# Optimization experiments

Measured on AMD Instinct MI355X. Metric: run time of the kernel, lower is better.

Reference implementation:

```python
import math
import jax
import jax.numpy as jnp
from jax import lax

D_MODEL = 1024
BATCH = 16
SEQ = 4096
DEPTH = 2

MEM_LEN = 256
N_EVEN = (DEPTH + 1) // 2
N_ODD = DEPTH // 2
NORM_EPS = 1e-6

RW_HEAD_DIM = 64
RW_DIM = D_MODEL // 2
RW_HEADS = RW_DIM // RW_HEAD_DIM
RW_DECAY_RANK = 64
RW_A_RANK = 64
RW_GATE_RANK = 128
RW_GN_EPS = 64e-5
RW_PROJ = 3 * RW_DIM + RW_DECAY_RANK + RW_A_RANK + RW_GATE_RANK

SSD_HEAD_DIM = 64
SSD_DIM = D_MODEL // 2
SSD_HEADS = SSD_DIM // SSD_HEAD_DIM
SSD_GROUPS = 2
SSD_STATE = 128
SSD_CONV = 3
SSD_CHUNK = 128
SSD_CONV_DIM = SSD_DIM + 2 * SSD_GROUPS * SSD_STATE
SSD_PROJ = SSD_DIM + SSD_CONV_DIM + SSD_HEADS

AB_PROJ = RW_PROJ + SSD_PROJ
AB_OUT = RW_DIM + SSD_DIM

HG_HEADS = 8
HG_KEY_DIM = 128
HG_VAL_DIM = D_MODEL // HG_HEADS
HG_KEY_WIDTH = HG_HEADS * HG_KEY_DIM
HG_VAL_WIDTH = HG_HEADS * HG_VAL_DIM
HG_CHUNK = 64
HG_PROJ = 3 * HG_KEY_WIDTH + 2 * HG_VAL_WIDTH

XA_HEADS = 4
XA_HEAD_DIM = D_MODEL // XA_HEADS
FFN_DIM = ((8 * D_MODEL + 3 * 256 - 1) // (3 * 256)) * 256


def rms_norm(x, gain):
    xf = x.astype(jnp.float32)
    y = xf * lax.rsqrt(jnp.mean(xf * xf, axis=-1, keepdims=True) + NORM_EPS)
    return (y * gain.astype(jnp.float32)).astype(x.dtype)


def flip_time(z):
    return jnp.flip(z, axis=1)


def centred_shift(z):
    prev = jnp.pad(z[:, :-1], ((0, 0), (1, 0), (0, 0)))
    nxt = jnp.pad(z[:, 1:], ((0, 0), (0, 1), (0, 0)))
    return 0.5 * (prev + nxt)


def centred_depthwise_conv(u, w, b):
    out = lax.conv_general_dilated(
        u, w[:, None, :].astype(u.dtype), window_strides=(1,),
        padding=[(SSD_CONV // 2, SSD_CONV // 2)],
        dimension_numbers=('NWC', 'WIO', 'NWC'), feature_group_count=u.shape[-1])
    return out + b.astype(u.dtype)


def rwkv7_scan(r, w, k, v, kk, a):
    nb, _, nh, n = r.shape

    def step(state, inp):
        r_t, w_t, k_t, v_t, kk_t, a_t = inp
        sa = jnp.einsum('bhvk,bhk->bhv', state, -kk_t)
        state = (state * w_t[:, :, None, :]
                 + sa[..., None] * (kk_t * a_t)[:, :, None, :]
                 + v_t[..., None] * k_t[:, :, None, :])
        return state, jnp.einsum('bhvk,bhk->bhv', state, r_t)

    xs = tuple(jnp.moveaxis(z, 1, 0) for z in (r, w, k, v, kk, a))
    _, out = lax.scan(step, jnp.zeros((nb, nh, n, n), jnp.float32), xs)
    return jnp.moveaxis(out, 0, 1)


def rwkv7_branch(p, w0, w2, a0, a2, g2, k_k, k_a, r_k, gn_w, gn_b):
    nb, t, _ = p.shape
    o1, o2, o3 = RW_DIM, 2 * RW_DIM, 3 * RW_DIM
    o4 = o3 + RW_DECAY_RANK
    o5 = o4 + RW_A_RANK
    r, k, v = p[..., :o1], p[..., o1:o2], p[..., o2:o3]
    wd, ad, gd = p[..., o3:o4], p[..., o4:o5], p[..., o5:]

    def heads(z):
        return z.reshape(nb, t, RW_HEADS, RW_HEAD_DIM)

    a = jax.nn.sigmoid(a0 + ad @ a2)
    g = jax.nn.sigmoid(gd) @ g2
    kk = heads(k * k_k)
    kk = kk / jnp.maximum(jnp.linalg.norm(kk, axis=-1, keepdims=True), 1e-12)
    k = k * (1.0 + (a - 1.0) * k_a)
    w_lora = jnp.tanh(wd)

    def decay(d):
        w = -jax.nn.softplus(-(w0[d] + w_lora @ w2[d])) - 0.5
        return heads(jnp.exp(-jnp.exp(w)))

    rh, kh, vh, ah = heads(r), heads(k), heads(v), heads(a)
    o_fwd = rwkv7_scan(rh, decay(0), kh, vh, kk, ah)
    o_bwd = flip_time(rwkv7_scan(flip_time(rh), flip_time(decay(1)), flip_time(kh),
                                 flip_time(vh), flip_time(kk), flip_time(ah)))
    o = o_fwd + o_bwd
    mu = jnp.mean(o, axis=-1, keepdims=True)
    var = jnp.mean(jnp.square(o - mu), axis=-1, keepdims=True)
    o = (o - mu) * lax.rsqrt(var + RW_GN_EPS)
    o = o * gn_w.reshape(RW_HEADS, RW_HEAD_DIM) + gn_b.reshape(RW_HEADS, RW_HEAD_DIM)
    o = o + jnp.sum(rh * kh * r_k, axis=-1, keepdims=True) * vh
    return o.reshape(nb, t, RW_DIM) * g


def ssd_chunked(xs, dt, a, bm, cm):
    nb, t = xs.shape[0], xs.shape[1]
    nc, L = t // SSD_CHUNK, SSD_CHUNK
    J = SSD_HEADS // SSD_GROUPS
    xdt = (xs * dt[..., None]).reshape(nb, nc, L, SSD_GROUPS, J, SSD_HEAD_DIM)
    la = (dt * a).reshape(nb, nc, L, SSD_GROUPS, J).transpose(0, 3, 4, 1, 2)
    bc = bm.reshape(nb, nc, L, SSD_GROUPS, SSD_STATE)
    cc = cm.reshape(nb, nc, L, SSD_GROUPS, SSD_STATE)
    cum = jnp.cumsum(la, axis=-1)
    tri = jnp.tril(jnp.ones((L, L), bool))
    decay = jnp.exp(jnp.where(tri, cum[..., :, None] - cum[..., None, :], -jnp.inf))
    scores = jnp.einsum('bclgn,bcsgn->bgcls', cc, bc)
    y_diag = jnp.einsum('bgjcls,bcsgjp->bclgjp', scores[:, :, None] * decay, xdt)
    states = jnp.einsum('bclgn,bgjcl,bclgjp->bcgjpn', bc, jnp.exp(cum[..., -1:] - cum), xdt)
    tot = jnp.pad(cum[..., -1], ((0, 0), (0, 0), (0, 0), (1, 0)))
    ctot = jnp.cumsum(tot, axis=-1)
    tri_c = jnp.tril(jnp.ones((nc + 1, nc + 1), bool))
    decay_c = jnp.exp(jnp.where(tri_c, ctot[..., :, None] - ctot[..., None, :], -jnp.inf))
    states = jnp.concatenate([jnp.zeros_like(states[:, :1]), states], axis=1)
    carried = jnp.einsum('bgjzc,bcgjpn->bzgjpn', decay_c, states)[:, :-1]
    y_off = jnp.einsum('bclgn,bcgjpn,bgjcl->bclgjp', cc, carried, jnp.exp(cum))
    return (y_diag + y_off).reshape(nb, t, SSD_HEADS, SSD_HEAD_DIM)


def ssd_branch(p, conv_w, conv_b, dt_bias, a_log, d_skip, norm_w):
    nb, t, _ = p.shape
    gn = SSD_GROUPS * SSD_STATE
    z = p[..., :SSD_DIM].astype(jnp.float32)
    xbc = p[..., SSD_DIM:SSD_DIM + SSD_CONV_DIM]
    dt_raw = p[..., SSD_DIM + SSD_CONV_DIM:].astype(jnp.float32)
    xbc = jax.nn.silu(centred_depthwise_conv(xbc, conv_w, conv_b)).astype(jnp.float32)
    xs = xbc[..., :SSD_DIM].reshape(nb, t, SSD_HEADS, SSD_HEAD_DIM)
    bm = xbc[..., SSD_DIM:SSD_DIM + gn].reshape(nb, t, SSD_GROUPS, SSD_STATE)
    cm = xbc[..., SSD_DIM + gn:].reshape(nb, t, SSD_GROUPS, SSD_STATE)
    dt_f = jax.nn.softplus(dt_raw + dt_bias[0])
    dt_b = jax.nn.softplus(dt_raw + dt_bias[1])
    y_f = ssd_chunked(xs, dt_f, -jnp.exp(a_log[0]), bm, cm)
    y_b = flip_time(ssd_chunked(flip_time(xs), flip_time(dt_b), -jnp.exp(a_log[1]),
                                flip_time(bm), flip_time(cm)))
    y = y_f + y_b + d_skip[:, None] * xs
    y = (y.reshape(nb, t, SSD_DIM) * jax.nn.silu(z)).reshape(nb, t, SSD_GROUPS, SSD_DIM // SSD_GROUPS)
    y = y * lax.rsqrt(jnp.mean(y * y, axis=-1, keepdims=True) + NORM_EPS)
    return y.reshape(nb, t, SSD_DIM) * norm_w


def rwkv_ssd_mixer(h, w_in, w_out, rw_mu, rw_w0, rw_w2, rw_a0, rw_a2, rw_g2, rw_k_k, rw_k_a,
                   rw_r_k, rw_gn_w, rw_gn_b, ssd_conv_w, ssd_conv_b, ssd_dt_bias, ssd_a_log,
                   ssd_d, ssd_norm_w):
    p = h @ w_in
    p_rw = p[..., :RW_PROJ].astype(jnp.float32)
    p_rw = p_rw + rw_mu * (centred_shift(p_rw) - p_rw)
    o_rw = rwkv7_branch(p_rw, rw_w0, rw_w2, rw_a0, rw_a2, rw_g2, rw_k_k, rw_k_a, rw_r_k,
                        rw_gn_w, rw_gn_b)
    o_ssd = ssd_branch(p[..., RW_PROJ:], ssd_conv_w, ssd_conv_b, ssd_dt_bias, ssd_a_log,
                       ssd_d, ssd_norm_w)
    o = jnp.concatenate([o_rw, o_ssd], axis=-1).astype(h.dtype)
    return o @ w_out


def gla_chunked(q, k, v, log_f):
    nb, t, nh, dk = q.shape
    dv = v.shape[-1]
    nc, L = t // HG_CHUNK, HG_CHUNK

    def to_chunks(z):
        return z.reshape(nb, nc, L, nh, z.shape[-1]).transpose(1, 0, 3, 2, 4)

    tri = jnp.tril(jnp.ones((L, L), bool))[..., None]

    def step(state, inp):
        qc, kc, vc, gc = inp
        bcum = jnp.cumsum(gc, axis=2)
        decay = jnp.exp(jnp.where(tri, bcum[:, :, :, None, :] - bcum[:, :, None, :, :], -jnp.inf))
        attn = jnp.einsum('bhld,bhlsd,bhsd->bhls', qc, decay, kc)
        out = (jnp.einsum('bhls,bhsv->bhlv', attn, vc)
               + jnp.einsum('bhld,bhdv->bhlv', qc * jnp.exp(bcum), state))
        last = bcum[:, :, -1:, :]
        state = (state * jnp.exp(bcum[:, :, -1, :])[..., None]
                 + jnp.einsum('bhsd,bhsv->bhdv', kc * jnp.exp(last - bcum), vc))
        return state, out

    xs = (to_chunks(q), to_chunks(k), to_chunks(v), to_chunks(log_f))
    _, out = lax.scan(step, jnp.zeros((nb, nh, dk, dv), jnp.float32), xs)
    return out.transpose(1, 0, 3, 2, 4).reshape(nb, t, nh, dv)


def hgrn2_mixer(h, w_in, w_out, norm_w, lb):
    nb, t, _ = h.shape
    kw, vw = HG_KEY_WIDTH, HG_VAL_WIDTH
    p = (h @ w_in).astype(jnp.float32)
    q, f_fwd, f_bwd = p[..., :kw], p[..., kw:2 * kw], p[..., 2 * kw:3 * kw]
    i, g = p[..., 3 * kw:3 * kw + vw], p[..., 3 * kw + vw:]

    def kheads(z):
        return z.reshape(nb, t, HG_HEADS, HG_KEY_DIM)

    def gates(f_raw):
        f = lb + (1.0 - lb) * jax.nn.sigmoid(f_raw)
        return kheads(1.0 - f), kheads(jnp.log(f))

    k_f, lf_f = gates(f_fwd)
    k_b, lf_b = gates(f_bwd)
    qh = kheads(q)
    ih = i.reshape(nb, t, HG_HEADS, HG_VAL_DIM)
    o = (gla_chunked(qh, k_f, ih, lf_f)
         + flip_time(gla_chunked(flip_time(qh), flip_time(k_b), flip_time(ih), flip_time(lf_b))))
    o = o * lax.rsqrt(jnp.mean(o * o, axis=-1, keepdims=True) + NORM_EPS)
    o = o * norm_w.reshape(HG_HEADS, HG_VAL_DIM)
    o = o.reshape(nb, t, vw) * jax.nn.silu(g)
    return o.astype(h.dtype) @ w_out


def memory_cross_attention(h, m, wq, wkv, wo):
    nb, t, _ = h.shape
    nm = m.shape[1]
# ... rest of the reference not shown
```

## Files before the change

### kernel.hip

```cpp
#include <hip/hip_runtime.h>
#include <hip/hip_cooperative_groups.h>
#include <cstdio>
#include <cstdint>
namespace cg = cooperative_groups;

#ifndef MK_COOP
#define MK_COOP 1
#endif

#define LAS __attribute__((address_space(3)))
typedef unsigned short bf16_t;
typedef short bf16x8 __attribute__((ext_vector_type(8)));
typedef float f32x4 __attribute__((ext_vector_type(4)));
typedef float f32x2 __attribute__((ext_vector_type(2)));
typedef unsigned u32x4 __attribute__((ext_vector_type(4)));
typedef unsigned u32x2 __attribute__((ext_vector_type(2)));

constexpr int NB = 16, SEQ = 4096, T = NB * SEQ, D = 1024;
constexpr int ABPAD = 3584, ABP = 3336;
constexpr int HGP = 5120;
constexpr int FFN = 2816;
constexpr int NPHASE = 23;

constexpr size_t MiB = 1u << 20;
constexpr size_t WS_WAB = 1 * MiB, WS_WABO = 8 * MiB, WS_WHG = 10 * MiB, WS_WHGO = 20 * MiB, WS_WQ = 22 * MiB, WS_WKV = 26 * MiB, WS_WO = 34 * MiB,
                 WS_WF1 = 38 * MiB, WS_WF2 = 60 * MiB, WS_G2T = 71 * MiB, WS_MEMN = 72 * MiB, WS_KMEM = 88 * MiB, WS_VT = 104 * MiB,
                 WS_PS = 120 * MiB, WS_H = 128 * MiB, WS_P = 256 * MiB, WS_PATT = 384 * MiB, WS_OMIX0 = 704 * MiB, WS_OMIX1 = 896 * MiB, WS_END = 1024 * MiB;
constexpr size_t DO_STATES = 0, DO_G = 128 * MiB, DO_SG = 192 * MiB, DO_BONUS = 208 * MiB, DO_TOT = 210 * MiB;

constexpr int LDS_BYTES = 163840;
constexpr int XLDS_OFF = 131072;

typedef __bf16 bf16x2_t __attribute__((ext_vector_type(2)));
__device__ __forceinline__ unsigned pk2(float lo, float hi) { const f32x2 v = {lo, hi}; return __builtin_bit_cast(unsigned, __builtin_convertvector(v, bf16x2_t)); }
__device__ __forceinline__ unsigned f2bf(float f) { return pk2(f, 0.f) & 0xffffu; }
__device__ __forceinline__ float bf2f(unsigned short b) { return __builtin_bit_cast(float, (unsigned)b << 16); }
__device__ __forceinline__ float bflo(unsigned u) { return __builtin_bit_cast(float, u << 16); }
__device__ __forceinline__ float bfhi(unsigned u) { return __builtin_bit_cast(float, u & 0xffff0000u); }
__device__ __forceinline__ float frcp(float x) { return __builtin_amdgcn_rcpf(x); }
__device__ __forceinline__ float sigmoidf_(float x) { return frcp(1.0f + __expf(-x)); }
__device__ __forceinline__ float siluf_(float x) { return x * frcp(1.0f + __expf(-x)); }
__device__ __forceinline__ float wave_sum(float v) {
#pragma unroll
    for (int o = 1; o < 64; o <<= 1) v += __shfl_xor(v, o);
    return v;
}
template <int CTRL> __device__ __forceinline__ float dppf(float x) { return __builtin_bit_cast(float, __builtin_amdgcn_mov_dpp(__builtin_bit_cast(int, x), CTRL, 0xf, 0xf, true)); }
__device__ __forceinline__ float sum8(float v) { v += dppf<0xB1>(v); v += dppf<0x4E>(v); v += dppf<0x141>(v); return v; }
#define LDS_WAIT() asm volatile("s_waitcnt lgkmcnt(0)" ::: "memory")

namespace pg8 {
constexpr int BM = 256, BK = 64, HALF = 128, HTB = HALF * BK * 2, STAGE_BYTES = 8 * HTB, NXCD = 8, WGM = 8;
__host__ __device__ __forceinline__ int lds_byte(int r, int c) { const int st = (r >> 4) * 2 + (c >> 5), rr = r & 15, cc = c & 31, ob = rr * 64 + cc * 2; return st * 1024 + (ob ^ (((ob >> 9) & 1) << 5)); }
__host__ __device__ __forceinline__ void stage_rc(int b, int& R, int& C) { const int st = b / 1024, sb = b % 1024, swz = sb ^ (((sb >> 9) & 1) << 5); R = (st >> 1) * 16 + swz / 64; C = (st & 1) * 32 + (swz % 64) / 2; }
__host__ __device__ __forceinline__ int perm32(int rho) { const int n = rho >> 4, i = rho & 15; return 8 * (i >> 2) + 4 * n + (i & 3); }

struct Unit { int pm, pn, z; };
struct Gemm {
    const bf16_t* A; const bf16_t* Bt; int lda, ldb, K, nM, nN, nZ, zdiv; long sAo, sAi, sBo, sBi, sCo, sCi;
    __device__ __forceinline__ long offA(const Unit& u) const { return (long)(u.z / zdiv) * sAo + (long)(u.z % zdiv) * sAi + (long)u.pm * BM * lda; }
    __device__ __forceinline__ long offB(const Unit& u) const { return (long)(u.z / zdiv) * sBo + (long)(u.z % zdiv) * sBi + (long)u.pn * BM * ldb; }
    __device__ __forceinline__ long offC(const Unit& u) const { return (long)(u.z / zdiv) * sCo + (long)(u.z % zdiv) * sCi; }
};
__device__ __forceinline__ Gemm make_gemm(const bf16_t* A, const bf16_t* Bt, int M, int N, int K, int lda, int ldb) {
    Gemm g; g.A = A; g.Bt = Bt; g.lda = lda; g.ldb = ldb; g.K = K; g.nM = M / BM; g.nN = N / BM; g.nZ = 1; g.zdiv = 1; g.sAo = g.sAi = g.sBo = g.sBi = g.sCo = g.sCi = 0; return g;
}
struct Order {
    int nM, nN, nwg, total, G, c;
    __device__ __forceinline__ void init(const Gemm& g, int G_, int c_) { nM = g.nM; nN = g.nN; nwg = nM * nN; total = nwg * g.nZ; G = G_; c = c_; }
    __device__ __forceinline__ bool next(int i, Unit& u) const {
        const long L = (long)i * G + c; if (L >= total) return false;
        u.z = (int)(L / nwg); int wgid = (int)(L % nwg);
        { const int q = nwg / NXCD, r = nwg % NXCD, xcd = wgid % NXCD, off = wgid / NXCD; wgid = (xcd < r ? xcd * (q + 1) : r * (q + 1) + (xcd - r) * q) + off; }
        const int nig = WGM * nN, gid = wgid / nig, fm = gid * WGM, gsz = (nM - fm) < WGM ? (nM - fm) : WGM;
        u.pm = fm + ((wgid % nig) % gsz); u.pn = (wgid % nig) / gsz; return true;
    }
};

__device__ __forceinline__ unsigned cvt_pk_bf16(float lo, float hi) { return pk2(lo, hi); }

__device__ __forceinline__ void row_scales(const float* PS, int rowbase, int fq, float (&rs)[2][4]) {
#pragma unroll
    for (int ai = 0; ai < 2; ++ai)
#pragma unroll
        for (int m = 0; m < 4; ++m) { const f32x4 p = *(const f32x4*)(PS + (size_t)(rowbase + ai * HALF + m * 16) * 16 + fq * 4);
            float s = (p[0] + p[1]) + (p[2] + p[3]); s += __shfl_xor(s, 16); s += __shfl_xor(s, 32); rs[ai][m] = rsqrtf(s * (1.f / 1024.f) + 1e-6f); }
}
__device__ __forceinline__ void row_scales_lds(const LAS float* PSL, int rloc  , int fq, float (&rs)[2][4]) {
// ... 64 lines not shown
        const int col0 = u.pn * BM + wc * 32 + 4 * fq;
#pragma unroll
        for (int ai = 0; ai < 2; ++ai)
#pragma unroll
            for (int m = 0; m < 4; ++m) { const int row = u.pm * BM + ai * HALF + wr * 64 + m * 16 + fr; const size_t off = (size_t)row * ldc + col0; float ss = 0.f;
#pragma unroll
                for (int bj = 0; bj < 2; ++bj)
#pragma unroll
                    for (int n = 0; n < 2; ++n) { const f32x4 bs = *(const f32x4*)(base + off + bj * HALF + n * 16); const f32x4 o = bs + acc[ai][bj][m][n]; *(f32x4*)(out + off + bj * HALF + n * 16) = o;
                        ss += (o[0] * o[0] + o[1] * o[1]) + (o[2] * o[2] + o[3] * o[3]);
                        u32x2 w; w.x = cvt_pk_bf16(o[0], o[1]); w.y = cvt_pk_bf16(o[2], o[3]); *(u32x2*)(HB + off + bj * HALF + n * 16) = w; }
                ss += __shfl_xor(ss, 16); ss += __shfl_xor(ss, 32);
                if (fq == 0) PS[(size_t)row * 16 + u.pn * 4 + wc] = ss; }
    }
};
struct EpiResidB {
    static constexpr bool PERM = false, PSLDS = false;
    const float* basef; bf16_t* HB; float* PS; int ldc;
    __device__ __forceinline__ void operator()(const f32x4 (&acc)[2][2][4][2], const Unit& u, long coff, int wr, int wc, int fr, int fq, LAS unsigned char* xl) const {
        const int col0 = u.pn * BM + wc * 32 + 4 * fq;
#pragma unroll
        for (int ai = 0; ai < 2; ++ai)
#pragma unroll
            for (int m = 0; m < 4; ++m) { const int row = u.pm * BM + ai * HALF + wr * 64 + m * 16 + fr; const size_t off = (size_t)row * ldc + col0; float ss = 0.f;
#pragma unroll
                for (int bj = 0; bj < 2; ++bj)
#pragma unroll
                    for (int n = 0; n < 2; ++n) { f32x4 bs;
                        if (basef) bs = *(const f32x4*)(basef + off + bj * HALF + n * 16);
                        else { const u32x2 hb = *(const u32x2*)(HB + off + bj * HALF + n * 16); bs = (f32x4){bflo(hb.x), bfhi(hb.x), bflo(hb.y), bfhi(hb.y)}; }
                        const f32x4 o = bs + acc[ai][bj][m][n];
                        ss += (o[0] * o[0] + o[1] * o[1]) + (o[2] * o[2] + o[3] * o[3]);
                        u32x2 w; w.x = cvt_pk_bf16(o[0], o[1]); w.y = cvt_pk_bf16(o[2], o[3]); *(u32x2*)(HB + off + bj * HALF + n * 16) = w; }
                ss += __shfl_xor(ss, 16); ss += __shfl_xor(ss, 32);
                if (fq == 0) PS[(size_t)row * 16 + u.pn * 4 + wc] = ss; }
    }
};
struct EpiSwiglu {
    static constexpr bool PERM = true, PSLDS = true;
    bf16_t* O; int ldc; const float* PS;
    __device__ __forceinline__ void operator()(const f32x4 (&acc)[2][2][4][2], const Unit& u, long coff, int wr, int wc, int fr, int fq, LAS unsigned char* xl) const {
        const int row0 = u.pm * BM + wr * 64 + fr, col0 = u.pn * HALF + wc * 32 + 8 * fq;
        float rs[2][4]; row_scales_lds((const LAS float*)(xl + 8192), wr * 64 + fr, fq, rs);
#pragma unroll
        for (int ai = 0; ai < 2; ++ai)
#pragma unroll
            for (int m = 0; m < 4; ++m) { bf16_t* rowp = O + (size_t)(row0 + ai * HALF + m * 16) * ldc + col0; float r[8]; const float sc_ = rs[ai][m];
#pragma unroll
                for (int n = 0; n < 2; ++n)
#pragma unroll
                    for (int i = 0; i < 4; ++i) { const float g = acc[ai][0][m][n][i] * sc_, uu = acc[ai][1][m][n][i] * sc_; r[n * 4 + i] = siluf_(g) * uu; }
                u32x4 w; w.x = cvt_pk_bf16(r[0], r[1]); w.y = cvt_pk_bf16(r[2], r[3]); w.z = cvt_pk_bf16(r[4], r[5]); w.w = cvt_pk_bf16(r[6], r[7]);
                *(u32x4*)rowp = w; }
    }
};
struct EpiSoftmax {
    static constexpr bool PERM = true, PSLDS = false;
    bf16_t* O; int ldc;
    __device__ __forceinline__ void operator()(f32x4 (&acc)[2][2][4][2], const Unit& u, long coff, int wr, int wc, int fr, int fq, LAS unsigned char* xl) const {
        LAS float* XM = (LAS float*)xl; LAS float* XS = (LAS float*)(xl + 4096);
#pragma unroll
        for (int ai = 0; ai < 2; ++ai)
#pragma unroll
            for (int m = 0; m < 4; ++m) { float mx = -3.0e38f;
#pragma unroll
                for (int bj = 0; bj < 2; ++bj)
#pragma unroll
                    for (int n = 0; n < 2; ++n)
#pragma unroll
                        for (int i = 0; i < 4; ++i) mx = fmaxf(mx, acc[ai][bj][m][n][i]);
                mx = fmaxf(mx, __shfl_xor(mx, 16)); mx = fmaxf(mx, __shfl_xor(mx, 32));
                if (fq == 0) XM[(ai * HALF + wr * 64 + m * 16 + fr) * 4 + wc] = mx; }
        LDS_WAIT(); __builtin_amdgcn_s_barrier(); asm volatile("" ::: "memory");
#pragma unroll
        for (int ai = 0; ai < 2; ++ai)
#pragma unroll
            for (int m = 0; m < 4; ++m) { const f32x4 mm = *(const LAS f32x4*)(XM + (ai * HALF + wr * 64 + m * 16 + fr) * 4);
                const float mx = fmaxf(fmaxf(mm[0], mm[1]), fmaxf(mm[2], mm[3])); float s = 0.f;
#pragma unroll
                for (int bj = 0; bj < 2; ++bj)
#pragma unroll
                    for (int n = 0; n < 2; ++n)
#pragma unroll
// ... 45 lines not shown
    for (int a = 0; a < 2; ++a)
#pragma unroll
        for (int b = 0; b < 2; ++b)
#pragma unroll
            for (int m = 0; m < 4; ++m)
#pragma unroll
                for (int n = 0; n < 2; ++n) acc[a][b][m][n] = (f32x4){0.f, 0.f, 0.f, 0.f};
    bf16x8 At[4][2], B0[2][2], B1[2][2];
    const char* cA = (const char*)g.A + 2 * g.offA(cur); const char* cB = (const char*)g.Bt + 2 * g.offB(cur);
    PG8_STAGE(PG8_SB(0, 0), cB, voffB); PG8_STAGE(PG8_SB(0, 1), cB + hstepB, voffB); PG8_STAGE(PG8_SA(0, 0), cA, voffA); PG8_STAGE(PG8_SA(0, 1), cA + hstepA, voffA);
    if (wr == 1) PG8_BAR;
    PG8_WAIT_V(2); PG8_BAR;
    PG8_STAGE(PG8_SB(1, 0), cB + kstep, voffB); PG8_STAGE(PG8_SA(1, 0), cA + kstep, voffA); PG8_STAGE(PG8_SB(1, 1), cB + hstepB + kstep, voffB);
    PG8_WAIT_V(6); PG8_BAR;
    for (;;) {
        const bool has_next = S.next(ui + 1, nxt);
        const char* nA = has_next ? (const char*)g.A + 2 * g.offA(nxt) : cA; const char* nB = has_next ? (const char*)g.Bt + 2 * g.offB(nxt) : cB;
        for (int t = 0; t < nt; t += 2) {
            const bool last = (t == nt - 2);
            const char* a1 = cA + (size_t)(t + 1) * kstep;
            const char* a2 = last ? nA : cA + (size_t)(t + 2) * kstep; const char* b2 = last ? nB : cB + (size_t)(t + 2) * kstep;
            const char* a3 = a2 + kstep; const char* b3 = b2 + kstep;
            if constexpr (Epi::PSLDS) { if (last) {
                const char* psrc = (const char*)(E.PS + (size_t)cur.pm * (BM * 16)) + tid * 16;
#pragma unroll
                for (int _i = 0; _i < 2; ++_i) __builtin_amdgcn_global_load_lds((const unsigned*)(psrc + _i * 8192), (LAS unsigned*)(xl + 8192 + ldsw + _i * 8192), 16, 0, 0); } }
            PG8_LDB(B0, 0, 0); PG8_LDB(B1, 0, 1); PG8_SCHED; PG8_LDA(At, 0, 0); PG8_STAGE(PG8_SA(1, 1), a1 + hstepA, voffA);
            PG8_WAIT_V(8); PG8_WAIT_L(0); PG8_BAR; PG8_MMA(0, 0, At, B0); PG8_MMA(0, 1, At, B1); PG8_BAR; PG8_SCHED;
            PG8_LDA(At, 0, 1); PG8_STAGE(PG8_SB(0, 0), b2, voffB); PG8_STAGE(PG8_SB(0, 1), b2 + hstepB, voffB); PG8_STAGE(PG8_SA(0, 0), a2, voffA);
            PG8_WAIT_V(8); PG8_WAIT_L(0); PG8_BAR; PG8_MMA(1, 0, At, B0); PG8_MMA(1, 1, At, B1); PG8_BAR; PG8_SCHED;
            PG8_LDB(B0, 1, 0); PG8_LDB(B1, 1, 1); PG8_SCHED; PG8_LDA(At, 1, 0); PG8_STAGE(PG8_SA(0, 1), a2 + hstepA, voffA);
            PG8_WAIT_V(8); PG8_WAIT_L(0); PG8_BAR; PG8_MMA(0, 0, At, B0); PG8_MMA(0, 1, At, B1); PG8_BAR; PG8_SCHED;
            PG8_LDA(At, 1, 1); PG8_STAGE(PG8_SB(1, 0), b3, voffB); PG8_STAGE(PG8_SB(1, 1), b3 + hstepB, voffB); PG8_STAGE(PG8_SA(1, 0), a3, voffA);
            PG8_WAIT_V(8); PG8_WAIT_L(0); PG8_BAR; PG8_MMA(1, 0, At, B0); PG8_MMA(1, 1, At, B1); PG8_BAR; PG8_SCHED;
        }
        if constexpr (ALIGN_EPI) { if (wr == 0) PG8_BAR; }
        E(acc, cur, g.offC(cur), wr, wc, fr, fq, xl);
        if (!has_next) break;
#pragma unroll
        for (int a = 0; a < 2; ++a)
#pragma unroll
            for (int b = 0; b < 2; ++b)
#pragma unroll
                for (int m = 0; m < 4; ++m)
#pragma unroll
                    for (int n = 0; n < 2; ++n) acc[a][b][m][n] = (f32x4){0.f, 0.f, 0.f, 0.f};
        cur = nxt; cA = nA; cB = nB; ++ui;
// ... 620 lines not shown
            __builtin_amdgcn_fence(__ATOMIC_ACQUIRE, "agent");
            asm volatile("s_waitcnt vmcnt(0)" ::: "memory");
        }
    }
    __syncthreads();
}


struct Args { const float* in[35]; float* out; unsigned char* ws; int ph_lo, ph_hi; };
static_assert(sizeof(Args) == 304, "Args layout");

__global__ void __launch_bounds__(512, 2) mk_fwd(Args args) {
    extern __shared__ __attribute__((aligned(16))) unsigned char lds_raw[];
    LAS unsigned char* lds = (LAS unsigned char*)lds_raw; LAS unsigned char* xl = lds + XLDS_OFF;
    const int G = gridDim.x, bx = blockIdx.x, NGW = G * 8;
#define LOCAL_IDS int tid = threadIdx.x; asm volatile("" : "+v"(tid)); const int lane = tid & 63, wave = __builtin_amdgcn_readfirstlane(tid >> 6), gw = bx * 8 + wave; (void)lane; (void)gw;
    typedef const __attribute__((address_space(4))) unsigned char* kaptr_t;
    kaptr_t ka = (kaptr_t)__builtin_amdgcn_kernarg_segment_ptr();
#define INP(k) (*(const float* const volatile __attribute__((address_space(4)))*)(ka + 8 * (k)))
    unsigned char* ws = *(unsigned char* const volatile __attribute__((address_space(4)))*)(ka + 288); float* out = *(float* const volatile __attribute__((address_space(4)))*)(ka + 280);
    const float* x = INP(0);
    bf16_t* WAB = (bf16_t*)(ws + WS_WAB); bf16_t* WABO = (bf16_t*)(ws + WS_WABO); bf16_t* WHG = (bf16_t*)(ws + WS_WHG); bf16_t* WHGO = (bf16_t*)(ws + WS_WHGO);
    bf16_t* WQ = (bf16_t*)(ws + WS_WQ); bf16_t* WKV = (bf16_t*)(ws + WS_WKV); bf16_t* WO = (bf16_t*)(ws + WS_WO); bf16_t* WF1 = (bf16_t*)(ws + WS_WF1); bf16_t* WF2 = (bf16_t*)(ws + WS_WF2);
    bf16_t* G2T = (bf16_t*)(ws + WS_G2T); bf16_t* MEMN = (bf16_t*)(ws + WS_MEMN); bf16_t* KMEM = (bf16_t*)(ws + WS_KMEM); bf16_t* VT = (bf16_t*)(ws + WS_VT);
    bf16_t* H = (bf16_t*)(ws + WS_H); bf16_t* P = (bf16_t*)(ws + WS_P); bf16_t* PATT = (bf16_t*)(ws + WS_PATT); bf16_t* OMIX0 = (bf16_t*)(ws + WS_OMIX0); bf16_t* OMIX1 = (bf16_t*)(ws + WS_OMIX1); float* PSB = (float*)(ws + WS_PS);
#define COMMA ,
    bf16_t* STATES = (bf16_t*)((unsigned char*)out + DO_STATES); bf16_t* GG = (bf16_t*)((unsigned char*)out + DO_G); bf16_t* SG = (bf16_t*)((unsigned char*)out + DO_SG);
    float* BONUS = (float*)((unsigned char*)out + DO_BONUS); float* TOT = (float*)((unsigned char*)out + DO_TOT);
    cg::grid_group grid = cg::this_grid();
    { volatile LAS unsigned* st_ = (volatile LAS unsigned*)(lds + LDS_BYTES - 16); if (threadIdx.x < 4) st_[threadIdx.x] = 0u; }
    __syncthreads();
    const XcdBarrier xbar = xcd_barrier_post((unsigned*)ws, (volatile LAS unsigned*)(lds + LDS_BYTES - 16));
    const int lo = *(const int volatile __attribute__((address_space(4)))*)(ka + 296), hi = *(const int volatile __attribute__((address_space(4)))*)(ka + 300);
#ifndef PH_EN
#define PH_EN(k) 1
#endif
#define IN(k) (PH_EN(k) && lo <= (k) && (k) < hi)
#ifndef DUP_MASK
#define DUP_MASK 0ull
#endif
#define REPS(k) (1 + (int)(((unsigned long long)(DUP_MASK) >> (k)) & 1ull))
#define PHASE(k) for (int rep_ = 0; rep_ < (IN(k) ? REPS(k) : 0); ++rep_, ((REPS(k) > 1) ? (grid.sync(), 0) : 0))
#define SEAM(k) do { if (IN(k) && IN((k) + 1)) xcd_barrier(xbar); } while (0)
    if (lo < 0) grid.sync();
#define RUN_GEMM(EPI, ALIGN, gd, ep) do { pg8::Order S_; S_.init(gd, G, bx); pg8::gemm_phase<EPI, ALIGN>(lds, xl, gd, S_, ep); } while (0)

    PHASE(0) { LOCAL_IDS
        LAS float* scr = (LAS float*)(lds + wave * 16384);
        constexpr int I_AB = 16 * 112, I_SQ = 16 * 32, I_HG = 16 * 160, I_KV = 16 * 64, I_F1 = 16 * 176, I_F2 = 44 * 32, I_G2 = 2 * 16;
        constexpr int NIT = I_AB + I_SQ + I_HG + I_SQ + 2 * I_SQ + 2 * I_KV + 2 * I_SQ + 2 * I_F1 + 2 * I_F2 + I_G2;
        for (int it = gw; it < NIT; it += NGW) {
            int r = it;
            if (r < I_AB) { transpose_item<0>(INP(3), 1024, ABP, WAB, scr, r, 112, lane); continue; } r -= I_AB;
            if (r < I_SQ) { transpose_item<0>(INP(4), 1024, 1024, WABO, scr, r, 32, lane); continue; } r -= I_SQ;
            if (r < I_HG) { transpose_item<0>(INP(22), 1024, HGP, WHG, scr, r, 160, lane, INP(2) + D); continue; } r -= I_HG;
            if (r < I_SQ) { transpose_item<0>(INP(23), 1024, 1024, WHGO, scr, r, 32, lane); continue; } r -= I_SQ;
            if (r < 2 * I_SQ) { const int l = r / I_SQ; transpose_item<0>(INP(28) + (size_t)l * D * D, 1024, 1024, WQ + (size_t)l * D * D, scr, r % I_SQ, 32, lane, INP(26) + l * D); continue; } r -= 2 * I_SQ;
            if (r < 2 * I_KV) { const int l = r / I_KV; transpose_item<0>(INP(29) + (size_t)l * D * 2048, 1024, 2048, WKV + (size_t)l * D * 2048, scr, r % I_KV, 64, lane); continue; } r -= 2 * I_KV;
            if (r < 2 * I_SQ) { const int l = r / I_SQ; transpose_item<0>(INP(30) + (size_t)l * D * D, 1024, 1024, WO + (size_t)l * D * D, scr, r % I_SQ, 32, lane); continue; } r -= 2 * I_SQ;
            if (r < 2 * I_F1) { const int l = r / I_F1; transpose_item<1>(INP(32) + (size_t)l * D * 2 * FFN, 1024, 2 * FFN, WF1 + (size_t)l * D * 2 * FFN, scr, r % I_F1, 176, lane, INP(31) + l * D); continue; } r -= 2 * I_F1;
            if (r < 2 * I_F2) { const int l = r / I_F2; transpose_item<0>(INP(33) + (size_t)l * FFN * D, FFN, 1024, WF2 + (size_t)l * FFN * D, scr, r % I_F2, 32, lane); continue; } r -= 2 * I_F2;
            transpose_item<0>(INP(10), 128, 512, G2T, scr, r, 16, lane);
        }
        rms_rows_phase(x, INP(2), H, T, gw, NGW, lane);
        for (int m = gw; m < 2 * 4096; m += NGW) { const int l = m >> 12, r = m & 4095; rms_row_bf16(INP(1) + (size_t)r * D, INP(27) + l * D, MEMN + (size_t)m * D, lane); }
        __syncthreads();
    }
    SEAM(0);
    PHASE(1) {
        { pg8::Gemm g = pg8::make_gemm(H, WAB, T, ABPAD, 1024, 1024, 1024); pg8::EpiBf16 E{P, ABPAD, 1.0f, nullptr}; RUN_GEMM(pg8::EpiBf16, true, g, E); }
        { pg8::Gemm g = pg8::make_gemm(MEMN, WKV, 4096, 1024, 1024, 1024, 1024); g.nZ = 2; g.sAo = 4096L * D; g.sBo = 2048L * D; g.sCo = 4096L * D; pg8::EpiBf16 E{KMEM, 1024, 1.0f, nullptr}; RUN_GEMM(pg8::EpiBf16, true, g, E); }
        { pg8::Gemm g = pg8::make_gemm(WKV + (size_t)1024 * D, MEMN, 1024, 4096, 1024, 1024, 1024); g.nZ = 2; g.sAo = 2048L * D; g.sBo = 4096L * D; g.sCo = 4096L * D; pg8::EpiBf16 E{VT, 4096, 1.0f, nullptr}; RUN_GEMM(pg8::EpiBf16, true, g, E); }
    }
    SEAM(1);
    PHASE(2) {
#ifndef DUP_RWKV
#define DUP_RWKV 0
#endif
#ifndef DUP_S1
#define DUP_S1 0
#endif
        for (int r2 = 0; r2 <= DUP_RWKV; ++r2)
        for (int cid = bx; cid < 256; cid += G)
            rwkv_chain(lds, cid, P, INP(5), INP(6), INP(7), INP(8), INP(9), INP(11), INP(12), INP(13), H, SG, BONUS);
        for (int r2 = 0; r2 <= DUP_S1; ++r2)
        for (int u = bx; u < 1024; u += G) ssd_s1_unit(lds, u, P, INP(16), INP(17), INP(18), INP(19), STATES, TOT);
        __syncthreads();
    }
    SEAM(2);
    PHASE(3) {
        { int k128 = 128; asm volatile("" : "+s"(k128)); pg8::Gemm g = pg8::make_gemm(SG, G2T, T, 512, k128, 128, 128); pg8::EpiBf16 E{GG, 512, 1.0f, nullptr}; RUN_GEMM(pg8::EpiBf16, true, g, E); }
        { LOCAL_IDS ssd_s2(STATES, OMIX1, TOT, bx * 512 + tid, G * 512); }
    }
    SEAM(3);
    PHASE(4) {
#ifndef DUP_S3
#define DUP_S3 0
#endif
        for (int r2 = 0; r2 <= DUP_S3; ++r2)
        for (int u = bx; u < 1024; u += G) ssd_s3_unit(lds, u, P, INP(16), INP(17), INP(18), INP(19), INP(20), INP(21), OMIX1, OMIX0);
        __syncthreads();
        { LOCAL_IDS rwkv_combine(P, H, BONUS, GG, INP(5), INP(14), INP(15), OMIX0, gw, NGW, lane); }
    }
    SEAM(4);
    PHASE(5) { pg8::Gemm g = pg8::make_gemm(OMIX0, WABO, T, 1024, 1024, 1024, 1024); pg8::EpiResidB E{x, H, PSB, 1024}; RUN_GEMM(pg8::EpiResidB, true, g, E); }
    SEAM(5);

#define ATTN_FFN(base, L, LASTEPI) \
    PHASE(base) { pg8::Gemm g = pg8::make_gemm(H, WQ + (size_t)(L) * D * D, T, 1024, 1024, 1024, 1024); pg8::EpiBf16PS E{P, 1024, 0.0625f, PSB}; RUN_GEMM(pg8::EpiBf16PS, true, g, E); } \
    SEAM(base); \
    PHASE(base + 1) { pg8::Gemm g = pg8::make_gemm(P, KMEM + (size_t)(L) * 4096 * D, SEQ, 256, 256, 1024, 1024); g.nZ = 64; g.zdiv = 4; \
        g.sAo = (long)SEQ * D; g.sAi = 256; g.sBo = 256L * D; g.sBi = 256; g.sCo = (long)SEQ * D; g.sCi = 256; pg8::EpiSoftmax E{PATT, 1024}; RUN_GEMM(pg8::EpiSoftmax, true, g, E); } \
    SEAM(base + 1); \
    PHASE(base + 2) { pg8::Gemm g = pg8::make_gemm(PATT, VT + (size_t)(L) * 4096 * D, SEQ, 256, 256, 1024, 4096); g.nZ = 64; g.zdiv = 4; \
        g.sAo = (long)SEQ * D; g.sAi = 256; g.sBo = 256; g.sBi = 256L * 4096; g.sCo = (long)SEQ * D; g.sCi = 256; pg8::EpiBf16 E{P, 1024, 1.0f, nullptr}; RUN_GEMM(pg8::EpiBf16, true, g, E); } \
    SEAM(base + 2); \
    PHASE(base + 3) { pg8::Gemm g = pg8::make_gemm(P, WO + (size_t)(L) * D * D, T, 1024, 1024, 1024, 1024); pg8::EpiResidB E{nullptr, H, PSB, 1024}; RUN_GEMM(pg8::EpiResidB, true, g, E); } \
    SEAM(base + 3); \
    PHASE(base + 4) { pg8::Gemm g = pg8::make_gemm(H, WF1 + (size_t)(L) * D * 2 * FFN, T, 2 * FFN, 1024, 1024, 1024); pg8::EpiSwiglu E{P, FFN, PSB}; RUN_GEMM(pg8::EpiSwiglu, true, g, E); } \
    SEAM(base + 4); \
    PHASE(base + 5) { pg8::Gemm g = pg8::make_gemm(P, WF2 + (size_t)(L) * FFN * D, T, 1024, FFN, FFN, FFN); LASTEPI } \
    SEAM(base + 5);

    ATTN_FFN(6, 0, pg8::EpiResidB E{nullptr COMMA H COMMA PSB COMMA 1024}; RUN_GEMM(pg8::EpiResidB, true, g, E);)

    PHASE(12) { pg8::Gemm g = pg8::make_gemm(H, WHG, T, HGP, 1024, 1024, 1024); pg8::EpiBf16PS E{P, HGP, 1.0f, PSB}; RUN_GEMM(pg8::EpiBf16PS, true, g, E); }
    SEAM(12);
    PHASE(13) {
#ifdef DUP_HGRN
        for (int cid = bx; cid < 256; cid += G) hgrn_chain(lds, cid, P, INP(25), OMIX1, 1024, 0, 0);
        grid.sync();
#endif
        for (int cid = bx; cid < 256; cid += G) hgrn_chain(lds, cid, P, INP(25), P, HGP, 1024, 1024); }
    SEAM(13);
    PHASE(14) { LOCAL_IDS hgrn_combine(P, INP(24), OMIX1, gw, NGW, lane); }
    SEAM(14);
    PHASE(15) { pg8::Gemm g = pg8::make_gemm(OMIX1, WHGO, T, 1024, 1024, 1024, 1024); pg8::EpiResidB E{nullptr, H, PSB, 1024}; RUN_GEMM(pg8::EpiResidB, true, g, E); }
    SEAM(15);

    ATTN_FFN(16, 1, pg8::EpiResidB E{nullptr COMMA H COMMA PSB COMMA 1024}; RUN_GEMM(pg8::EpiResidB, true, g, E);)

    PHASE(22) { LOCAL_IDS
        const float* fg = INP(34);
#pragma unroll 2
        for (int m = gw; m < T; m += NGW) {
            const f32x4 pa = *(const f32x4*)(PSB + (size_t)m * 16 + (lane & 3) * 4); float sq = (pa[0] + pa[1]) + (pa[2] + pa[3]); sq += __shfl_xor(sq, 1); sq += __shfl_xor(sq, 2);
            const float rs = rsqrtf(sq * (1.f / D) + 1e-6f);
            const bf16_t* hr = H + (size_t)m * D; float* orow = out + (size_t)m * D;
#pragma unroll
            for (int j = 0; j < 2; ++j) { const int c = (lane + 64 * j) * 8; const u32x4 hv = *(const u32x4*)(hr + c); const f32x4 g0 = *(const f32x4*)(fg + c), g1 = *(const f32x4*)(fg + c + 4);
                *(f32x4*)(orow + c) = (f32x4){bflo(hv.x) * rs * g0[0], bfhi(hv.x) * rs * g0[1], bflo(hv.y) * rs * g0[2], bfhi(hv.y) * rs * g0[3]};
                *(f32x4*)(orow + c + 4) = (f32x4){bflo(hv.z) * rs * g1[0], bfhi(hv.z) * rs * g1[1], bflo(hv.w) * rs * g1[2], bfhi(hv.w) * rs * g1[3]}; } }
    }
#undef IN
#undef SEAM
#undef RUN_GEMM
}

extern "C" void kernel_launch(void* const* d_in, const int* in_sizes, int n_in, void* d_out, int out_size, void* d_ws, size_t ws_size, hipStream_t stream) {
    static int grid = 0;
    if (grid == 0) {
        if (n_in != 35 || out_size != T * D || ws_size < WS_END) { fprintf(stderr, "kernel_launch: unexpected shapes (n_in %d out %d ws %zu)\n", n_in, out_size, ws_size); grid = -1; return; }
        int dev = 0, cus = 0, per_cu = 0;
        hipGetDevice(&dev); hipDeviceGetAttribute(&cus, hipDeviceAttributeMultiprocessorCount, dev);
        hipFuncSetAttribute((const void*)mk_fwd, hipFuncAttributeMaxDynamicSharedMemorySize, LDS_BYTES);
// ... 20 lines not shown
```

Before: 6.731 ms.

## Fold query and output projections into memory-side K and V weights per batch

Result: faster. 6.524 ms (-3.1%).

```diff
diff --git a/kernel.hip b/kernel.hip
--- a/kernel.hip
+++ b/kernel.hip
@@ -20,7 +20,7 @@
 constexpr int ABPAD = 3584, ABP = 3336;
 constexpr int HGP = 5120;
 constexpr int FFN = 2816;
-constexpr int NPHASE = 23;
+constexpr int NPHASE = 19;
 
 constexpr size_t MiB = 1u << 20;
 constexpr size_t WS_WAB = 1 * MiB, WS_WABO = 8 * MiB, WS_WHG = 10 * MiB, WS_WHGO = 20 * MiB, WS_WQ = 22 * MiB, WS_WKV = 26 * MiB, WS_WO = 34 * MiB,
@@ -57,13 +57,13 @@
 
 struct Unit { int pm, pn, z; };
 struct Gemm {
-    const bf16_t* A; const bf16_t* Bt; int lda, ldb, K, nM, nN, nZ, zdiv; long sAo, sAi, sBo, sBi, sCo, sCi;
+    const bf16_t* A; const bf16_t* Bt; int lda, ldb, K, nM, nN, nZ, zdiv, psz; long sAo, sAi, sBo, sBi, sCo, sCi;
     __device__ __forceinline__ long offA(const Unit& u) const { return (long)(u.z / zdiv) * sAo + (long)(u.z % zdiv) * sAi + (long)u.pm * BM * lda; }
     __device__ __forceinline__ long offB(const Unit& u) const { return (long)(u.z / zdiv) * sBo + (long)(u.z % zdiv) * sBi + (long)u.pn * BM * ldb; }
     __device__ __forceinline__ long offC(const Unit& u) const { return (long)(u.z / zdiv) * sCo + (long)(u.z % zdiv) * sCi; }
 };
 __device__ __forceinline__ Gemm make_gemm(const bf16_t* A, const bf16_t* Bt, int M, int N, int K, int lda, int ldb) {
-    Gemm g; g.A = A; g.Bt = Bt; g.lda = lda; g.ldb = ldb; g.K = K; g.nM = M / BM; g.nN = N / BM; g.nZ = 1; g.zdiv = 1; g.sAo = g.sAi = g.sBo = g.sBi = g.sCo = g.sCi = 0; return g;
+    Gemm g; g.A = A; g.Bt = Bt; g.lda = lda; g.ldb = ldb; g.K = K; g.nM = M / BM; g.nN = N / BM; g.nZ = 1; g.zdiv = 1; g.psz = 0; g.sAo = g.sAi = g.sBo = g.sBi = g.sCo = g.sCi = 0; return g;
 }
 struct Order {
     int nM, nN, nwg, total, G, c;
@@ -174,7 +174,7 @@
 #pragma unroll
         for (int ai = 0; ai < 2; ++ai)
 #pragma unroll
-            for (int m = 0; m < 4; ++m) { const int row = u.pm * BM + ai * HALF + wr * 64 + m * 16 + fr; const size_t off = (size_t)row * ldc + col0; float ss = 0.f;
+            for (int m = 0; m < 4; ++m) { const int row = (int)(coff / ldc) + u.pm * BM + ai * HALF + wr * 64 + m * 16 + fr; const size_t off = (size_t)row * ldc + col0; float ss = 0.f;
 #pragma unroll
                 for (int bj = 0; bj < 2; ++bj)
 #pragma unroll
@@ -211,6 +211,61 @@
     bf16_t* O; int ldc;
     __device__ __forceinline__ void operator()(f32x4 (&acc)[2][2][4][2], const Unit& u, long coff, int wr, int wc, int fr, int fq, LAS unsigned char* xl) const {
         LAS float* XM = (LAS float*)xl; LAS float* XS = (LAS float*)(xl + 4096);
+#pragma unroll
+        for (int ai = 0; ai < 2; ++ai)
+#pragma unroll
+            for (int m = 0; m < 4; ++m) { float mx = -3.0e38f;
+#pragma unroll
+                for (int bj = 0; bj < 2; ++bj)
+#pragma unroll
+                    for (int n = 0; n < 2; ++n)
+#pragma unroll
+                        for (int i = 0; i < 4; ++i) mx = fmaxf(mx, acc[ai][bj][m][n][i]);
+                mx = fmaxf(mx, __shfl_xor(mx, 16)); mx = fmaxf(mx, __shfl_xor(mx, 32));
+                if (fq == 0) XM[(ai * HALF + wr * 64 + m * 16 + fr) * 4 + wc] = mx; }
+        LDS_WAIT(); __builtin_amdgcn_s_barrier(); asm volatile("" ::: "memory");
+#pragma unroll
+        for (int ai = 0; ai < 2; ++ai)
+#pragma unroll
+            for (int m = 0; m < 4; ++m) { const f32x4 mm = *(const LAS f32x4*)(XM + (ai * HALF + wr * 64 + m * 16 + fr) * 4);
+                const float mx = fmaxf(fmaxf(mm[0], mm[1]), fmaxf(mm[2], mm[3])); float s = 0.f;
+#pragma unroll
+                for (int bj = 0; bj < 2; ++bj)
+#pragma unroll
+                    for (int n = 0; n < 2; ++n)
+#pragma unroll
+                        for (int i = 0; i < 4; ++i) { const float e = __expf(acc[ai][bj][m][n][i] - mx); acc[ai][bj][m][n][i] = e; s += e; }
+                s += __shfl_xor(s, 16); s += __shfl_xor(s, 32);
+                if (fq == 0) XS[(ai * HALF + wr * 64 + m * 16 + fr) * 4 + wc] = s; }
+        LDS_WAIT(); __builtin_amdgcn_s_barrier(); asm volatile("" ::: "memory");
+        const int row0 = u.pm * BM + wr * 64 + fr, col0 = wc * 32 + 8 * fq; bf16_t* base = O + coff;
+#pragma unroll
+        for (int ai = 0; ai < 2; ++ai)
+#pragma unroll
+            for (int m = 0; m < 4; ++m) { const f32x4 ss = *(const LAS f32x4*)(XS + (ai * HALF + wr * 64 + m * 16 + fr) * 4);
+                const float inv = frcp((ss[0] + ss[1]) + (ss[2] + ss[3])); bf16_t* rowp = base + (size_t)(row0 + ai * HALF + m * 16) * ldc + col0;
+#pragma unroll
+                for (int bj = 0; bj < 2; ++bj) { const f32x4 v0 = acc[ai][bj][m][0] * inv, v1 = acc[ai][bj][m][1] * inv;
+                    u32x4 w; w.x = cvt_pk_bf16(v0[0], v0[1]); w.y = cvt_pk_bf16(v0[2], v0[3]); w.z = cvt_pk_bf16(v1[0], v1[1]); w.w = cvt_pk_bf16(v1[2], v1[3]);
+                    *(u32x4*)(rowp + bj * HALF) = w; } }
+    }
+};
+
+struct EpiSoftmaxPS {
+    const float* PS;
+    static constexpr bool PERM = true, PSLDS = true;
+    bf16_t* O; int ldc;
+    __device__ __forceinline__ void operator()(f32x4 (&acc)[2][2][4][2], const Unit& u, long coff, int wr, int wc, int fr, int fq, LAS unsigned char* xl) const {
+        LAS float* XM = (LAS float*)xl; LAS float* XS = (LAS float*)(xl + 4096);
+        { float rs[2][4]; row_scales_lds((const LAS float*)(xl + 8192), wr * 64 + fr, fq, rs);
+#pragma unroll
+          for (int ai = 0; ai < 2; ++ai)
+#pragma unroll
+              for (int m = 0; m < 4; ++m)
+#pragma unroll
+                  for (int bj = 0; bj < 2; ++bj)
+#pragma unroll
+                      for (int n = 0; n < 2; ++n) acc[ai][bj][m][n] = acc[ai][bj][m][n] * rs[ai][m]; }
 #pragma unroll
         for (int ai = 0; ai < 2; ++ai)
 #pragma unroll
@@ -302,7 +357,7 @@
             const char* a2 = last ? nA : cA + (size_t)(t + 2) * kstep; const char* b2 = last ? nB : cB + (size_t)(t + 2) * kstep;
             const char* a3 = a2 + kstep; const char* b3 = b2 + kstep;
             if constexpr (Epi::PSLDS) { if (last) {
-                const char* psrc = (const char*)(E.PS + (size_t)cur.pm * (BM * 16)) + tid * 16;
+                const char* psrc = (const char*)(E.PS + (size_t)((cur.z / g.zdiv) * g.psz + cur.pm) * (BM * 16)) + tid * 16;
 #pragma unroll
                 for (int _i = 0; _i < 2; ++_i) __builtin_amdgcn_global_load_lds((const unsigned*)(psrc + _i * 8192), (LAS unsigned*)(xl + 8192 + ldsw + _i * 8192), 16, 0, 0); } }
             PG8_LDB(B0, 0, 0); PG8_LDB(B1, 0, 1); PG8_SCHED; PG8_LDA(At, 0, 0); PG8_STAGE(PG8_SA(1, 1), a1 + hstepA, voffA);
@@ -969,7 +1024,8 @@
     const float* x = INP(0);
     bf16_t* WAB = (bf16_t*)(ws + WS_WAB); bf16_t* WABO = (bf16_t*)(ws + WS_WABO); bf16_t* WHG = (bf16_t*)(ws + WS_WHG); bf16_t* WHGO = (bf16_t*)(ws + WS_WHGO);
     bf16_t* WQ = (bf16_t*)(ws + WS_WQ); bf16_t* WKV = (bf16_t*)(ws + WS_WKV); bf16_t* WO = (bf16_t*)(ws + WS_WO); bf16_t* WF1 = (bf16_t*)(ws + WS_WF1); bf16_t* WF2 = (bf16_t*)(ws + WS_WF2);
-    bf16_t* G2T = (bf16_t*)(ws + WS_G2T); bf16_t* MEMN = (bf16_t*)(ws + WS_MEMN); bf16_t* KMEM = (bf16_t*)(ws + WS_KMEM); bf16_t* VT = (bf16_t*)(ws + WS_VT);
+    bf16_t* G2T = (bf16_t*)(ws + WS_G2T); bf16_t* MEMN = (bf16_t*)(ws + WS_MEMN); bf16_t* KMEM = (bf16_t*)(ws + WS_KMEM);
+    bf16_t* WKT = (bf16_t*)out; bf16_t* VWT = (bf16_t*)((unsigned char*)out + 64 * MiB);
     bf16_t* H = (bf16_t*)(ws + WS_H); bf16_t* P = (bf16_t*)(ws + WS_P); bf16_t* PATT = (bf16_t*)(ws + WS_PATT); bf16_t* OMIX0 = (bf16_t*)(ws + WS_OMIX0); bf16_t* OMIX1 = (bf16_t*)(ws + WS_OMIX1); float* PSB = (float*)(ws + WS_PS);
 #define COMMA ,
     bf16_t* STATES = (bf16_t*)((unsigned char*)out + DO_STATES); bf16_t* GG = (bf16_t*)((unsigned char*)out + DO_G); bf16_t* SG = (bf16_t*)((unsigned char*)out + DO_SG);
@@ -995,20 +1051,22 @@
     PHASE(0) { LOCAL_IDS
         LAS float* scr = (LAS float*)(lds + wave * 16384);
         constexpr int I_AB = 16 * 112, I_SQ = 16 * 32, I_HG = 16 * 160, I_KV = 16 * 64, I_F1 = 16 * 176, I_F2 = 44 * 32, I_G2 = 2 * 16;
-        constexpr int NIT = I_AB + I_SQ + I_HG + I_SQ + 2 * I_SQ + 2 * I_KV + 2 * I_SQ + 2 * I_F1 + 2 * I_F2 + I_G2;
+        constexpr int NIT = I_AB + I_SQ + I_HG + I_SQ + 2 * I_KV + 2 * I_SQ + 2 * I_F1 + 2 * I_F2 + I_G2;
         for (int it = gw; it < NIT; it += NGW) {
             int r = it;
             if (r < I_AB) { transpose_item<0>(INP(3), 1024, ABP, WAB, scr, r, 112, lane); continue; } r -= I_AB;
             if (r < I_SQ) { transpose_item<0>(INP(4), 1024, 1024, WABO, scr, r, 32, lane); continue; } r -= I_SQ;
             if (r < I_HG) { transpose_item<0>(INP(22), 1024, HGP, WHG, scr, r, 160, lane, INP(2) + D); continue; } r -= I_HG;
             if (r < I_SQ) { transpose_item<0>(INP(23), 1024, 1024, WHGO, scr, r, 32, lane); continue; } r -= I_SQ;
-            if (r < 2 * I_SQ) { const int l = r / I_SQ; transpose_item<0>(INP(28) + (size_t)l * D * D, 1024, 1024, WQ + (size_t)l * D * D, scr, r % I_SQ, 32, lane, INP(26) + l * D); continue; } r -= 2 * I_SQ;
             if (r < 2 * I_KV) { const int l = r / I_KV; transpose_item<0>(INP(29) + (size_t)l * D * 2048, 1024, 2048, WKV + (size_t)l * D * 2048, scr, r % I_KV, 64, lane); continue; } r -= 2 * I_KV;
             if (r < 2 * I_SQ) { const int l = r / I_SQ; transpose_item<0>(INP(30) + (size_t)l * D * D, 1024, 1024, WO + (size_t)l * D * D, scr, r % I_SQ, 32, lane); continue; } r -= 2 * I_SQ;
             if (r < 2 * I_F1) { const int l = r / I_F1; transpose_item<1>(INP(32) + (size_t)l * D * 2 * FFN, 1024, 2 * FFN, WF1 + (size_t)l * D * 2 * FFN, scr, r % I_F1, 176, lane, INP(31) + l * D); continue; } r -= 2 * I_F1;
             if (r < 2 * I_F2) { const int l = r / I_F2; transpose_item<0>(INP(33) + (size_t)l * FFN * D, FFN, 1024, WF2 + (size_t)l * FFN * D, scr, r % I_F2, 32, lane); continue; } r -= 2 * I_F2;
             transpose_item<0>(INP(10), 128, 512, G2T, scr, r, 16, lane);
         }
+        for (size_t e8 = (size_t)bx * 512 + tid; e8 < (size_t)2 * D * D / 8; e8 += (size_t)G * 512) { const size_t idx = e8 * 8; const int l = (int)(idx / ((size_t)D * D)), k = (int)((idx % ((size_t)D * D)) / D);
+            const float gk = INP(26)[l * D + k]; const f32x4 a0 = *(const f32x4*)(INP(28) + idx), a1 = *(const f32x4*)(INP(28) + idx + 4);
+            u32x4 o; o.x = pk2(a0[0] * gk, a0[1] * gk); o.y = pk2(a0[2] * gk, a0[3] * gk); o.z = pk2(a1[0] * gk, a1[1] * gk); o.w = pk2(a1[2] * gk, a1[3] * gk); *(u32x4*)(WQ + idx) = o; }
         rms_rows_phase(x, INP(2), H, T, gw, NGW, lane);
         for (int m = gw; m < 2 * 4096; m += NGW) { const int l = m >> 12, r = m & 4095; rms_row_bf16(INP(1) + (size_t)r * D, INP(27) + l * D, MEMN + (size_t)m * D, lane); }
         __syncthreads();
@@ -1016,8 +1074,7 @@
     SEAM(0);
     PHASE(1) {
         { pg8::Gemm g = pg8::make_gemm(H, WAB, T, ABPAD, 1024, 1024, 1024); pg8::EpiBf16 E{P, ABPAD, 1.0f, nullptr}; RUN_GEMM(pg8::EpiBf16, true, g, E); }
-        { pg8::Gemm g = pg8::make_gemm(MEMN, WKV, 4096, 1024, 1024, 1024, 1024); g.nZ = 2; g.sAo = 4096L * D; g.sBo = 2048L * D; g.sCo = 4096L * D; pg8::EpiBf16 E{KMEM, 1024, 1.0f, nullptr}; RUN_GEMM(pg8::EpiBf16, true, g, E); }
-        { pg8::Gemm g = pg8::make_gemm(WKV + (size_t)1024 * D, MEMN, 1024, 4096, 1024, 1024, 1024); g.nZ = 2; g.sAo = 2048L * D; g.sBo = 4096L * D; g.sCo = 4096L * D; pg8::EpiBf16 E{VT, 4096, 1.0f, nullptr}; RUN_GEMM(pg8::EpiBf16, true, g, E); }
+        { pg8::Gemm g = pg8::make_gemm(MEMN, WKV, 4096, 2048, 1024, 1024, 1024); g.nZ = 2; g.sAo = 4096L * D; g.sBo = 2048L * D; g.sCo = 4096L * 2048; pg8::EpiBf16 E{KMEM, 2048, 1.0f, nullptr}; RUN_GEMM(pg8::EpiBf16, true, g, E); }
     }
     SEAM(1);
     PHASE(2) {
@@ -1050,44 +1107,41 @@
         { LOCAL_IDS rwkv_combine(P, H, BONUS, GG, INP(5), INP(14), INP(15), OMIX0, gw, NGW, lane); }
     }
     SEAM(4);
-    PHASE(5) { pg8::Gemm g = pg8::make_gemm(OMIX0, WABO, T, 1024, 1024, 1024, 1024); pg8::EpiResidB E{x, H, PSB, 1024}; RUN_GEMM(pg8::EpiResidB, true, g, E); }
+    PHASE(5) { { pg8::Gemm g = pg8::make_gemm(OMIX0, WABO, T, 1024, 1024, 1024, 1024); pg8::EpiResidB E{x, H, PSB, 1024}; RUN_GEMM(pg8::EpiResidB, true, g, E); }
+        for (int l = 0; l < 2; ++l) {
+            { pg8::Gemm g = pg8::make_gemm(KMEM + (size_t)l * 4096 * 2048, WQ + (size_t)l * D * D, 256, 1024, 256, 2048, 1024); g.nZ = 64; g.zdiv = 4;
+              g.sAo = 256L * 2048; g.sAi = 256; g.sBo = 0; g.sBi = 256; g.sCo = 4L * 256 * 1024; g.sCi = 256L * 1024; pg8::EpiBf16 E{WKT + (size_t)l * 16777216, 1024, 0.0625f, nullptr}; RUN_GEMM(pg8::EpiBf16, true, g, E); }
+            { pg8::Gemm g = pg8::make_gemm(WO + (size_t)l * D * D, KMEM + (size_t)l * 4096 * 2048 + 1024, 1024, 256, 256, 1024, 2048); g.nZ = 64; g.zdiv = 4;
+              g.sAo = 0; g.sAi = 256; g.sBo = 256L * 2048; g.sBi = 256; g.sCo = 1024L * 1024; g.sCi = 256; pg8::EpiBf16 E{VWT + (size_t)l * 16777216, 1024, 1.0f, nullptr}; RUN_GEMM(pg8::EpiBf16, true, g, E); }
+        } }
     SEAM(5);
 
-#define ATTN_FFN(base, L, LASTEPI) \
-    PHASE(base) { pg8::Gemm g = pg8::make_gemm(H, WQ + (size_t)(L) * D * D, T, 1024, 1024, 1024, 1024); pg8::EpiBf16PS E{P, 1024, 0.0625f, PSB}; RUN_GEMM(pg8::EpiBf16PS, true, g, E); } \
+#define ATTN_FFN(base, L) \
+    PHASE(base) { pg8::Gemm g = pg8::make_gemm(H, WKT + (size_t)(L) * 16777216, SEQ, 256, 1024, 1024, 1024); g.nZ = 64; g.zdiv = 4; g.psz = 16; \
+        g.sAo = (long)SEQ * D; g.sAi = 0; g.sBo = 4L * 256 * 1024; g.sBi = 256L * 1024; g.sCo = (long)SEQ * D; g.sCi = 256; pg8::EpiSoftmaxPS E{PSB, PATT, 1024}; RUN_GEMM(pg8::EpiSoftmaxPS, true, g, E); } \
     SEAM(base); \
-    PHASE(base + 1) { pg8::Gemm g = pg8::make_gemm(P, KMEM + (size_t)(L) * 4096 * D, SEQ, 256, 256, 1024, 1024); g.nZ = 64; g.zdiv = 4; \
-        g.sAo = (long)SEQ * D; g.sAi = 256; g.sBo = 256L * D; g.sBi = 256; g.sCo = (long)SEQ * D; g.sCi = 256; pg8::EpiSoftmax E{PATT, 1024}; RUN_GEMM(pg8::EpiSoftmax, true, g, E); } \
+    PHASE(base + 1) { pg8::Gemm g = pg8::make_gemm(PATT, VWT + (size_t)(L) * 16777216, SEQ, 1024, 1024, 1024, 1024); g.nZ = 16; g.zdiv = 1; \
+        g.sAo = (long)SEQ * D; g.sBo = 1024L * 1024; g.sCo = (long)SEQ * D; pg8::EpiResidB E{nullptr, H, PSB, 1024}; RUN_GEMM(pg8::EpiResidB, true, g, E); } \
     SEAM(base + 1); \
-    PHASE(base + 2) { pg8::Gemm g = pg8::make_gemm(PATT, VT + (size_t)(L) * 4096 * D, SEQ, 256, 256, 1024, 4096); g.nZ = 64; g.zdiv = 4; \
-        g.sAo = (long)SEQ * D; g.sAi = 256; g.sBo = 256; g.sBi = 256L * 4096; g.sCo = (long)SEQ * D; g.sCi = 256; pg8::EpiBf16 E{P, 1024, 1.0f, nullptr}; RUN_GEMM(pg8::EpiBf16, true, g, E); } \
+    PHASE(base + 2) { pg8::Gemm g = pg8::make_gemm(H, WF1 + (size_t)(L) * D * 2 * FFN, T, 2 * FFN, 1024, 1024, 1024); pg8::EpiSwiglu E{P, FFN, PSB}; RUN_GEMM(pg8::EpiSwiglu, true, g, E); } \
     SEAM(base + 2); \
-    PHASE(base + 3) { pg8::Gemm g = pg8::make_gemm(P, WO + (size_t)(L) * D * D, T, 1024, 1024, 1024, 1024); pg8::EpiResidB E{nullptr, H, PSB, 1024}; RUN_GEMM(pg8::EpiResidB, true, g, E); } \
-    SEAM(base + 3); \
-    PHASE(base + 4) { pg8::Gemm g = pg8::make_gemm(H, WF1 + (size_t)(L) * D * 2 * FFN, T, 2 * FFN, 1024, 1024, 1024); pg8::EpiSwiglu E{P, FFN, PSB}; RUN_GEMM(pg8::EpiSwiglu, true, g, E); } \
-    SEAM(base + 4); \
-    PHASE(base + 5) { pg8::Gemm g = pg8::make_gemm(P, WF2 + (size_t)(L) * FFN * D, T, 1024, FFN, FFN, FFN); LASTEPI } \
-    SEAM(base + 5);
-
-    ATTN_FFN(6, 0, pg8::EpiResidB E{nullptr COMMA H COMMA PSB COMMA 1024}; RUN_GEMM(pg8::EpiResidB, true, g, E);)
-
-    PHASE(12) { pg8::Gemm g = pg8::make_gemm(H, WHG, T, HGP, 1024, 1024, 1024); pg8::EpiBf16PS E{P, HGP, 1.0f, PSB}; RUN_GEMM(pg8::EpiBf16PS, true, g, E); }
+    PHASE(base + 3) { pg8::Gemm g = pg8::make_gemm(P, WF2 + (size_t)(L) * FFN * D, T, 1024, FFN, FFN, FFN); pg8::EpiResidB E{nullptr, H, PSB, 1024}; RUN_GEMM(pg8::EpiResidB, true, g, E); } \
+    SEAM(base + 3);
+
+    ATTN_FFN(6, 0)
+
+    PHASE(10) { pg8::Gemm g = pg8::make_gemm(H, WHG, T, HGP, 1024, 1024, 1024); pg8::EpiBf16PS E{P, HGP, 1.0f, PSB}; RUN_GEMM(pg8::EpiBf16PS, true, g, E); }
+    SEAM(10);
+    PHASE(11) { for (int cid = bx; cid < 256; cid += G) hgrn_chain(lds, cid, P, INP(25), P, HGP, 1024, 1024); }
+    SEAM(11);
+    PHASE(12) { LOCAL_IDS hgrn_combine(P, INP(24), OMIX1, gw, NGW, lane); }
     SEAM(12);
-    PHASE(13) {
-#ifdef DUP_HGRN
-        for (int cid = bx; cid < 256; cid += G) hgrn_chain(lds, cid, P, INP(25), OMIX1, 1024, 0, 0);
-        grid.sync();
-#endif
-        for (int cid = bx; cid < 256; cid += G) hgrn_chain(lds, cid, P, INP(25), P, HGP, 1024, 1024); }
+    PHASE(13) { pg8::Gemm g = pg8::make_gemm(OMIX1, WHGO, T, 1024, 1024, 1024, 1024); pg8::EpiResidB E{nullptr, H, PSB, 1024}; RUN_GEMM(pg8::EpiResidB, true, g, E); }
     SEAM(13);
-    PHASE(14) { LOCAL_IDS hgrn_combine(P, INP(24), OMIX1, gw, NGW, lane); }
-    SEAM(14);
-    PHASE(15) { pg8::Gemm g = pg8::make_gemm(OMIX1, WHGO, T, 1024, 1024, 1024, 1024); pg8::EpiResidB E{nullptr, H, PSB, 1024}; RUN_GEMM(pg8::EpiResidB, true, g, E); }
-    SEAM(15);
-
-    ATTN_FFN(16, 1, pg8::EpiResidB E{nullptr COMMA H COMMA PSB COMMA 1024}; RUN_GEMM(pg8::EpiResidB, true, g, E);)
-
-    PHASE(22) { LOCAL_IDS
+
+    ATTN_FFN(14, 1)
+
+    PHASE(18) { LOCAL_IDS
         const float* fg = INP(34);
 #pragma unroll 2
         for (int m = gw; m < T; m += NGW) {
```
